# Kernel tuning notes

Measured on AMD Instinct MI355X. Metric: run time of the kernel, lower is better.

Reference implementation:

```python
"""Hybrid decoder trunk: 4 layers, each with parallel head groups (Hymba-style).

Per layer l (residual stream h: (B, S, D)):
  u = RMSNorm(h)
  z = u @ W_in[l]                     one combined projection, columns partitioned:
    HGRN2 group : q, f, i, g          (4 x 1024)
    GLA group   : q, k (2 x 512), v, r (2 x 1024), low-rank gate code (16)
  HGRN2 (8 heads, key=value dim 128): f = lb_l + (1-lb_l) sigmoid(zf),
      S_t = diag(f_t) S_{t-1} + (1-f_t) i_t^T, o_t = S_t^T q_t, per-head RMSNorm, * silu(g)
  GLA (4 heads, dk 128, dv 256): causal short conv + silu on q,k,v,
      alpha_t = sigmoid(code_t W_a + b)^(1/16), S_t = diag(alpha_t) S_{t-1} + k_t v_t^T,
      o_t = S_t^T q_t, per-head RMSNorm, * silu(r)
  h += concat(hgrn2, gla) @ W_out[l]
  h += relu(RMSNorm(h) @ W_up)^2 @ W_down
  h += sigmoid(RMSNorm(h) @ W_pg) * (p[l] @ W_pp)
Output RMSNorm(h).
Inputs: x (B,S,D), p (DEPTH,B,S,256), stacked per-layer weights, shared lower-bound logits.
Output: (B, S, D).
"""
import jax, jax.numpy as jnp
from jax import lax

D_MODEL = 2048
BATCH = 1
SEQ = 16384
DEPTH = 4

PLE_DIM = 256
D_FF = 4 * D_MODEL
MIX_WIDTH = D_MODEL
HG_WIDTH = MIX_WIDTH // 2
HG_HEAD_DIM = 128
HG_HEADS = HG_WIDTH // HG_HEAD_DIM
GLA_WIDTH = MIX_WIDTH - HG_WIDTH
GLA_HEADS = 4
GLA_DV = GLA_WIDTH // GLA_HEADS
GLA_DK = GLA_DV // 2
GLA_KEY_WIDTH = GLA_HEADS * GLA_DK
GLA_GATE_RANK = 16
GLA_GATE_NORM = 16.0
CONV_WIDTH = 4
CHUNK = 64
EPS = 1e-6

SPLIT_POINTS = (
    HG_WIDTH,
    2 * HG_WIDTH,
    3 * HG_WIDTH,
    4 * HG_WIDTH,
    4 * HG_WIDTH + GLA_KEY_WIDTH,
    4 * HG_WIDTH + 2 * GLA_KEY_WIDTH,
    4 * HG_WIDTH + 2 * GLA_KEY_WIDTH + GLA_WIDTH,
    4 * HG_WIDTH + 2 * GLA_KEY_WIDTH + 2 * GLA_WIDTH,
)
IN_WIDTH = 4 * HG_WIDTH + 2 * GLA_KEY_WIDTH + 2 * GLA_WIDTH + GLA_GATE_RANK
CONV_CH = 2 * GLA_KEY_WIDTH + GLA_WIDTH


def rmsnorm(x, g):
    xf = x.astype(jnp.float32)
    y = xf * lax.rsqrt(jnp.mean(xf * xf, axis=-1, keepdims=True) + EPS)
    return (y * g.astype(jnp.float32)).astype(x.dtype)


def head_rmsnorm(o, g):
    B, S, H, dv = o.shape
    y = o * lax.rsqrt(jnp.mean(o * o, axis=-1, keepdims=True) + EPS)
    return (y * g.astype(jnp.float32).reshape(H, dv)).reshape(B, S, H * dv)


def causal_short_conv(x, w):
    S = x.shape[1]
    xp = jnp.pad(x, ((0, 0), (CONV_WIDTH - 1, 0), (0, 0)))
    return sum(xp[:, j:j + S] * w[j] for j in range(CONV_WIDTH))


def chunked_gated_recurrence(q, k, v, log_a):
    """S_t = diag(a_t) S_{t-1} + k_t v_t^T ; o_t = S_t^T q_t, in chunkwise form.
    q, k, log_a: (B,S,H,dk); v: (B,S,H,dv). Returns (B,S,H,dv) float32."""
    B, S, H, dk = q.shape
    dv = v.shape[-1]
    n = S // CHUNK

    def to_chunks(t):
        return t.astype(jnp.float32).reshape(B, n, CHUNK, H, t.shape[-1]).transpose(1, 0, 3, 2, 4)

    qc, kc, vc, ac = to_chunks(q), to_chunks(k), to_chunks(v), to_chunks(log_a)
    causal = jnp.tril(jnp.ones((CHUNK, CHUNK), dtype=bool))[:, :, None]

    def step(state, inp):
        qi, ki, vi, ai = inp
        b = jnp.cumsum(ai, axis=2)
        diff = b[:, :, :, None, :] - b[:, :, None, :, :]
        decay = jnp.exp(jnp.where(causal, diff, -jnp.inf))
        scores = jnp.einsum('bhtc,bhsc,bhtsc->bhts', qi, ki, decay)
        o_intra = jnp.einsum('bhts,bhsv->bhtv', scores, vi)
        o_inter = jnp.einsum('bhtc,bhcv->bhtv', qi * jnp.exp(b), state)
        b_last = b[:, :, -1:, :]
        k_dec = ki * jnp.exp(b_last - b)
        new_state = jnp.exp(b_last[:, :, 0, :])[..., None] * state + jnp.einsum('bhsc,bhsv->bhcv', k_dec, vi)
        return new_state, o_intra + o_inter

    state0 = jnp.zeros((B, H, dk, dv), jnp.float32)
    _, o = lax.scan(step, state0, (qc, kc, vc, ac))
    return o.transpose(1, 0, 3, 2, 4).reshape(B, S, H, dv)


def setup_inputs(seed: int = 0) -> dict:
    key = jax.random.key(seed)
    ks = jax.random.split(key, 24)
    f32 = jnp.float32

    def nrm(k, shape, scale):
        return jax.random.normal(k, shape, f32) * scale

    def gain(k, shape):
        return 1.0 + 0.02 * jax.random.normal(k, shape, f32)

    return {
        "x": nrm(ks[0], (BATCH, SEQ, D_MODEL), 1.0),
        "p": nrm(ks[1], (DEPTH, BATCH, SEQ, PLE_DIM), 1.0),
        "g_mix": gain(ks[2], (DEPTH, D_MODEL)),
        "w_in": nrm(ks[3], (DEPTH, D_MODEL, IN_WIDTH), D_MODEL ** -0.5),
        "lb_logits": nrm(ks[4], (DEPTH, HG_WIDTH), 1.0),
        "g_hg_norm": gain(ks[5], (DEPTH, HG_WIDTH)),
        "conv_w": nrm(ks[6], (DEPTH, CONV_WIDTH, CONV_CH), CONV_WIDTH ** -0.5),
        "w_gla_gate": nrm(ks[7], (DEPTH, GLA_GATE_RANK, GLA_KEY_WIDTH), GLA_GATE_RANK ** -0.5),
        "b_gla_gate": nrm(ks[8], (DEPTH, GLA_KEY_WIDTH), 0.1),
        "g_gla_norm": gain(ks[9], (DEPTH, GLA_WIDTH)),
        "w_out": nrm(ks[10], (DEPTH, MIX_WIDTH, D_MODEL), MIX_WIDTH ** -0.5),
        "g_mlp": gain(ks[11], (DEPTH, D_MODEL)),
        "w_up": nrm(ks[12], (DEPTH, D_MODEL, D_FF), D_MODEL ** -0.5),
        "w_down": nrm(ks[13], (DEPTH, D_FF, D_MODEL), D_FF ** -0.5),
        "g_ple": gain(ks[14], (DEPTH, D_MODEL)),
        "w_pg": nrm(ks[15], (DEPTH, D_MODEL, D_MODEL), D_MODEL ** -0.5),
        "w_pp": nrm(ks[16], (DEPTH, PLE_DIM, D_MODEL), PLE_DIM ** -0.5),
        "g_final": gain(ks[17], (D_MODEL,)),
    }


def reference(x, p, g_mix, w_in, lb_logits, g_hg_norm, conv_w, w_gla_gate, b_gla_gate,
              g_gla_norm, w_out, g_mlp, w_up, w_down, g_ple, w_pg, w_pp, g_final):
    f32 = jnp.float32
    B, S, _ = x.shape
    lb_cum = jnp.cumsum(jax.nn.softmax(lb_logits.astype(f32), axis=0), axis=0)
    h = x
    for l in range(DEPTH):
        u = rmsnorm(h, g_mix[l])
        z = u @ w_in[l]
        hq, hf, hi, hg, gq, gk, gv, gr, ga = jnp.split(z, SPLIT_POINTS, axis=-1)

        lb = lb_cum[l] - lb_cum[0]
        log_f = jnp.logaddexp(jnp.log(lb), jnp.log1p(-lb) + jax.nn.log_sigmoid(hf.astype(f32)))
        k_h = -jnp.expm1(log_f)
        hs = (B, S, HG_HEADS, HG_HEAD_DIM)
        o_h = chunked_gated_recurrence(hq.reshape(hs), k_h.reshape(hs), hi.reshape(hs), log_f.reshape(hs))
        y_h = head_rmsnorm(o_h, g_hg_norm[l]) * jax.nn.silu(hg.astype(f32))

        qkv = jax.nn.silu(causal_short_conv(jnp.concatenate([gq, gk, gv], axis=-1), conv_w[l]))
        cq, ck, cv = jnp.split(qkv, (GLA_KEY_WIDTH, 2 * GLA_KEY_WIDTH), axis=-1)
        log_alpha = jax.nn.log_sigmoid((ga @ w_gla_gate[l] + b_gla_gate[l]).astype(f32)) / GLA_GATE_NORM
        ks_ = (B, S, GLA_HEADS, GLA_DK)
        o_g = chunked_gated_recurrence((cq * GLA_DK ** -0.5).reshape(ks_), ck.reshape(ks_),
                                       cv.reshape(B, S, GLA_HEADS, GLA_DV), log_alpha.reshape(ks_))
        y_g = head_rmsnorm(o_g, g_gla_norm[l]) * jax.nn.silu(gr.astype(f32))

        y = jnp.concatenate([y_h, y_g], axis=-1).astype(h.dtype)
        h = h + y @ w_out[l]

        m = rmsnorm(h, g_mlp[l]) @ w_up[l]
        h = h + jnp.square(jax.nn.relu(m)) @ w_down[l]

        gate = jax.nn.sigmoid(rmsnorm(h, g_ple[l]) @ w_pg[l])
        h = h + gate * (p[l] @ w_pp[l])
    return rmsnorm(h, g_final)
```

## Files before the change

kernel.hip:

```cpp
#include <hip/hip_runtime.h>
#include <cstdio>
#include <cstdint>

#ifndef PROBE_GEMM
#define PROBE_GEMM 0
#endif
#ifndef PROBE_MIX
#define PROBE_MIX 0
#endif
#ifndef PROBE_BAR
#define PROBE_BAR 0
#endif
#ifndef PROBE_SCAN
#define PROBE_SCAN 0
#endif
#ifndef PROBE_GEMMR
#define PROBE_GEMMR 0
#endif
#ifndef PROBE_PRO
#define PROBE_PRO 0
#endif
#ifndef PROBE_G5
#define PROBE_G5 0
#endif
// ... 30 lines not shown
    __device__ __forceinline__ void done(const Unit&) const {}
};

typedef __bf16 bf16x2_t __attribute__((ext_vector_type(2)));
typedef float f32x2_t __attribute__((ext_vector_type(2)));
__device__ __forceinline__ unsigned cvt_pk_bf16(float lo, float hi) { const f32x2_t f = {lo, hi}; const bf16x2_t b = __builtin_convertvector(f, bf16x2_t); return __builtin_bit_cast(unsigned, b); }
__device__ __forceinline__ float bf_lo(unsigned w) { return __uint_as_float(w << 16); }
__device__ __forceinline__ float bf_hi(unsigned w) { return __uint_as_float(w & 0xffff0000u); }
__device__ __forceinline__ unsigned cvt_pk_fp8x4(float a, float b, float c, float d) { int w = 0; w = __builtin_amdgcn_cvt_pk_fp8_f32(a, b, w, false); w = __builtin_amdgcn_cvt_pk_fp8_f32(c, d, w, true); return (unsigned)w; }
typedef int i32x4_t __attribute__((ext_vector_type(4)));
typedef int i32x8_t __attribute__((ext_vector_type(8)));
__device__ __forceinline__ i32x8_t cat8(bf16x8 lo, bf16x8 hi) { const i32x4_t a = __builtin_bit_cast(i32x4_t, lo), b = __builtin_bit_cast(i32x4_t, hi); return __builtin_shufflevector(a, b, 0, 1, 2, 3, 4, 5, 6, 7); }
__device__ __forceinline__ float sum_xor16(float v) { const unsigned b = __builtin_bit_cast(unsigned, v); const auto r = __builtin_amdgcn_permlane16_swap(b, b, false, false); return __builtin_bit_cast(float, (unsigned)r[0]) + __builtin_bit_cast(float, (unsigned)r[1]); }
__device__ __forceinline__ float sum_xor32(float v) { const unsigned b = __builtin_bit_cast(unsigned, v); const auto r = __builtin_amdgcn_permlane32_swap(b, b, false, false); return __builtin_bit_cast(float, (unsigned)r[0]) + __builtin_bit_cast(float, (unsigned)r[1]); }
template <int CTRL> __device__ __forceinline__ float dpp_get(float v) { return __builtin_bit_cast(float, __builtin_amdgcn_mov_dpp(__builtin_bit_cast(int, v), CTRL, 0xF, 0xF, true)); }
__device__ __forceinline__ float get_xor1(float v) { return __builtin_bit_cast(float, __builtin_amdgcn_mov_dpp(__builtin_bit_cast(int, v), 0xB1, 0xF, 0xF, true)); }
constexpr float F8_WSCALE = 64.0f;

constexpr float RMS_EPS = 1e-6f;
constexpr int DMODEL = 2048;
constexpr int NSTAT = 32;

__device__ __forceinline__ void rstd_table(const float* stats, int pm, int wid, int lane, PG8_LAS float* tab) {
    const int t = wid * 64 + lane, row = t >> 1, half = t & 1;
    const f32x4* p = (const f32x4*)(stats + (size_t)(pm * BM + row) * NSTAT + half * 16);
    const f32x4 a = p[0], b = p[1], c = p[2], d = p[3];
    float s = (((a[0] + a[1]) + (a[2] + a[3])) + ((b[0] + b[1]) + (b[2] + b[3]))) + (((c[0] + c[1]) + (c[2] + c[3])) + ((d[0] + d[1]) + (d[2] + d[3])));
    s += get_xor1(s);
    if (half == 0) tab[row] = __builtin_amdgcn_rsqf(s * (1.0f / DMODEL) + RMS_EPS);
}

__host__ __device__ __forceinline__ size_t tile_rc(int row, int col, int ld) { return (((size_t)(row >> 4) * (ld >> 5) + (col >> 5)) << 9) + (row & 15) * 32 + (col & 31); }
__device__ __forceinline__ size_t tiled_off(int row, int ldc, int pn, int wc, int bj, int fq) { return (((size_t)(row >> 4) * (ldc >> 5) + pn * 8 + wc + bj * 4) << 9) + (row & 15) * 32 + 8 * fq; }
template <int ACT, bool TILED = false> struct EpiScaleBf16 {
    static constexpr bool PERM = true, AFTER_DRAIN = false;
    bf16_t* O; int ldc; const float* stats; PG8_LAS float* tab;
    __device__ __forceinline__ void prepare(const Unit& u, int wid, int lane, int par) const { if (ACT != 2) rstd_table(stats, u.pm, wid, lane, tab + par * 256); }
    __device__ __forceinline__ void operator()(const f32x4 (&acc)[2][2][4][2], const Unit& u, int wr, int wc, int fr, int fq, int wid, int lane, int par) const {
        const int rl0 = wr * 64 + fr, col0 = u.pn * BM + wc * 32 + 8 * fq;
#pragma unroll
        for (int ai = 0; ai < 2; ++ai)
#pragma unroll
            for (int m = 0; m < 4; ++m) { const int rl = rl0 + ai * HALF + m * 16; bf16_t* rowp = O + (size_t)(u.pm * BM + rl) * ldc + col0;
                float sc = 1.0f; if (ACT != 2) sc = tab[par * 256 + rl];
#pragma unroll
                for (int bj = 0; bj < 2; ++bj) { f32x4 v0 = acc[ai][bj][m][0] * sc, v1 = acc[ai][bj][m][1] * sc;
                    if (ACT == 1) {
#pragma unroll
                        for (int j = 0; j < 4; ++j) { const float a0 = fmaxf(v0[j], 0.f), a1 = fmaxf(v1[j], 0.f); v0[j] = a0 * a0; v1[j] = a1 * a1; } }
                    u32x4 w; w.x = cvt_pk_bf16(v0[0], v0[1]); w.y = cvt_pk_bf16(v0[2], v0[3]); w.z = cvt_pk_bf16(v1[0], v1[1]); w.w = cvt_pk_bf16(v1[2], v1[3]);
                    if constexpr (TILED) {
                        const int row = u.pm * BM + rl;
                        *(u32x4*)(O + (((size_t)(row >> 4) * (ldc >> 5) + u.pn * 8 + wc + bj * 4) << 9) + (row & 15) * 32 + 8 * fq) = w;
                    } else *(u32x4*)(rowp + bj * HALF) = w; } }
    }
};

template <int MODE> struct EpiResidual {
    static constexpr bool PERM = true, AFTER_DRAIN = false;
    const bf16_t* hin; bf16_t* hout; float* stats_out; const float* stats_in; const bf16_t* pp; int ldc; PG8_LAS float* tab; unsigned char* h8;
    __device__ __forceinline__ void prepare(const Unit& u, int wid, int lane, int par) const { if (MODE == 1) rstd_table(stats_in, u.pm, wid, lane, tab + par * 256); }
    __device__ __forceinline__ void operator()(const f32x4 (&acc)[2][2][4][2], const Unit& u, int wr, int wc, int fr, int fq, int wid, int lane, int par) const {
        const int rl0 = wr * 64 + fr, col0 = u.pn * BM + wc * 32 + 8 * fq;
#pragma unroll
        for (int ai = 0; ai < 2; ++ai) {
            u32x4 hv[4][2], pw[4][2];
#pragma unroll
            for (int m = 0; m < 4; ++m) { const size_t off = (size_t)(u.pm * BM + rl0 + ai * HALF + m * 16) * ldc + col0;
#pragma unroll
                for (int bj = 0; bj < 2; ++bj) { hv[m][bj] = *(const u32x4*)(hin + tiled_off(u.pm * BM + rl0 + ai * HALF + m * 16, ldc, u.pn, wc, bj, fq)); if (MODE == 1) pw[m][bj] = *(const u32x4*)(pp + tiled_off(u.pm * BM + rl0 + ai * HALF + m * 16, ldc, u.pn, wc, bj, fq)); } }
#pragma unroll
            for (int m = 0; m < 4; ++m) { const int rl = rl0 + ai * HALF + m * 16, row = u.pm * BM + rl; const size_t off = (size_t)row * ldc + col0; float ss = 0.f;
                float sc2 = 0.f; if (MODE == 1) sc2 = tab[par * 256 + rl] * (-1.4426950408889634f / F8_WSCALE);
#pragma unroll
                for (int bj = 0; bj < 2; ++bj) {
                    f32x4 v0 = acc[ai][bj][m][0], v1 = acc[ai][bj][m][1];
                    if (MODE == 1) {
                        const u32x4 q = pw[m][bj];
                        const float pv[8] = {bf_lo(q.x), bf_hi(q.x), bf_lo(q.y), bf_hi(q.y), bf_lo(q.z), bf_hi(q.z), bf_lo(q.w), bf_hi(q.w)};
#pragma unroll
                        for (int j = 0; j < 4; ++j) {
                            const float g0 = __builtin_amdgcn_rcpf(1.0f + __builtin_amdgcn_exp2f(v0[j] * sc2)), g1 = __builtin_amdgcn_rcpf(1.0f + __builtin_amdgcn_exp2f(v1[j] * sc2));
                            v0[j] = g0 * pv[j]; v1[j] = g1 * pv[4 + j]; }
                    }
                    const u32x4 h = hv[m][bj];
                    v0 = v0 + (f32x4){bf_lo(h.x), bf_hi(h.x), bf_lo(h.y), bf_hi(h.y)}; v1 = v1 + (f32x4){bf_lo(h.z), bf_hi(h.z), bf_lo(h.w), bf_hi(h.w)};
                    u32x4 w; w.x = cvt_pk_bf16(v0[0], v0[1]); w.y = cvt_pk_bf16(v0[2], v0[3]); w.z = cvt_pk_bf16(v1[0], v1[1]); w.w = cvt_pk_bf16(v1[2], v1[3]);
                    *(u32x4*)(hout + tiled_off(row, ldc, u.pn, wc, bj, fq)) = w;
                    if (MODE == 2) { u32x2 w8; w8.x = cvt_pk_fp8x4(v0[0], v0[1], v0[2], v0[3]); w8.y = cvt_pk_fp8x4(v1[0], v1[1], v1[2], v1[3]); const int bc = u.pn * BM + bj * HALF + wc * 32 + 8 * fq;
                        *(u32x2*)(h8 + ((((size_t)(row >> 4) * (ldc >> 6)) + (bc >> 6)) << 10) + (row & 15) * 64 + (bc & 63)) = w8; }
                    ss += (v0[0] * v0[0] + v0[1] * v0[1]) + (v0[2] * v0[2] + v0[3] * v0[3]) + (v1[0] * v1[0] + v1[1] * v1[1]) + (v1[2] * v1[2] + v1[3] * v1[3]);
                }
                ss = sum_xor16(ss); ss = sum_xor32(ss);
                if (fq == 0) stats_out[(size_t)row * NSTAT + u.pn * 4 + wc] = ss;
            }
            asm volatile("" ::: "memory");
        }
    }
};

struct EpiNull { static constexpr bool PERM = true, AFTER_DRAIN = false;
    __device__ __forceinline__ void prepare(const Unit&, int, int, int) const {}
    __device__ __forceinline__ void operator()(const f32x4 (&acc)[2][2][4][2], const Unit&, int, int, int, int, int, int, int) const {
#pragma unroll
        for (int a = 0; a < 2; ++a)
#pragma unroll
            for (int b = 0; b < 2; ++b)
#pragma unroll
                for (int m = 0; m < 4; ++m)
#pragma unroll
                    for (int n = 0; n < 2; ++n) asm volatile("" :: "v"(acc[a][b][m][n])); } };
__device__ __forceinline__ int fresh_lane() { int l; asm volatile("v_mbcnt_lo_u32_b32 %0, -1, 0\n\tv_mbcnt_hi_u32_b32 %0, -1, %0" : "=v"(l)); return l; }
template <class Epi, class Sched, bool ALIGN_EPI = false, bool SP2 = false, bool FP8 = false, bool ATILED = false, bool BTILED = true>
__device__ __forceinline__ void gemm_phase(PG8_LAS unsigned char* lds, const int wid_in, const Gemm g, const Sched& S, const Epi& E) {
    int wid = wid_in; asm volatile("" : "+s"(wid));
    const int lane = fresh_lane(), tid = wid * 64 + lane, wr = wid >> 2, wc = wid & 3, fr = lane & 15, fq = lane >> 4;
    const int K = g.K, nt = K / BK;
    unsigned voffA[2], voffB[2];
#pragma unroll
    for (int i = 0; i < 2; ++i) { int R, C; stage_rc(tid * 16 + i * 8192, R, C); const int Rb = Epi::PERM ? ((R & ~31) + perm32(R & 31)) : R;
        voffA[i] = ATILED ? (unsigned)((((R >> 4) * (K >> 5) + (C >> 5)) << 10) + (R & 15) * 64 + (C & 31) * 2) : (unsigned)(R * K + C) * 2u; voffB[i] = BTILED ? (unsigned)((((R >> 4) * (K >> 5) + (C >> 5)) << 10) + (R & 15) * 64 + (C & 31) * 2) : (unsigned)(Rb * K + C) * 2u; }
    const size_t kstep = (size_t)(BK * 2);
    const size_t kstepA = ATILED ? (size_t)2048 : kstep;
    const size_t kstepB = BTILED ? (size_t)2048 : kstep;
    const size_t hstep = (size_t)HALF * K * 2;
    const size_t tstep = 2 * hstep;
    const unsigned ldsw = (unsigned)wid * 1024u;
    const int aoff = lds_byte(wr * 64 + fr, fq * 8), boff = lds_byte(wc * 32 + fr, fq * 8);
#define PG8_SA(b, h) (((b) * 2 + (h)) * HTB)
#define PG8_SB(b, h) ((4 + (b) * 2 + (h)) * HTB)
#define PG8_STAGE(bufoff, gbase, voff) do { _Pragma("unroll") for (int _i = 0; _i < 2; ++_i) { unsigned _vo = (voff)[_i]; if constexpr (FP8) asm volatile("" : "+v"(_vo));    \
        __builtin_amdgcn_global_load_lds((const unsigned*)((const char*)(gbase) + _vo), (PG8_LAS unsigned*)(lds + (bufoff) + ldsw + _i * 8192), 16, 0, 0); } } while (0)
#define PG8_LDA(dst, b, h) do { _Pragma("unroll") for (int m = 0; m < 4; ++m) _Pragma("unroll") for (int k = 0; k < 2; ++k) dst[m][k] = *(const PG8_LAS bf16x8*)(lds + PG8_SA(b, h) + aoff + m * 2048 + k * 1024); } while (0)
#define PG8_LDB(dst, b, h) do { _Pragma("unroll") for (int n = 0; n < 2; ++n) _Pragma("unroll") for (int k = 0; k < 2; ++k) dst[n][k] = *(const PG8_LAS bf16x8*)(lds + PG8_SB(b, h) + boff + n * 2048 + k * 1024); } while (0)
#define PG8_MMA(ai, bj, At, Bt) do { __builtin_amdgcn_s_setprio(1); _Pragma("unroll") for (int m = 0; m < 4; ++m) _Pragma("unroll") for (int n = 0; n < 2; ++n) { \
        if constexpr (FP8) acc[ai][bj][m][n] = __builtin_amdgcn_mfma_scale_f32_16x16x128_f8f6f4(cat8(Bt[n][0], Bt[n][1]), cat8(At[m][0], At[m][1]), acc[ai][bj][m][n], 0, 0, 0, 0, 0, 0);   \
        else { _Pragma("unroll") for (int k = 0; k < 2; ++k) acc[ai][bj][m][n] = __builtin_amdgcn_mfma_f32_16x16x32_bf16(Bt[n][k], At[m][k], acc[ai][bj][m][n], 0, 0, 0); } } \
        __builtin_amdgcn_s_setprio(0); } while (0)
#define PG8_WAIT_V(n) asm volatile("s_waitcnt vmcnt(" #n ")" ::: "memory")
#define PG8_WAIT_L(n) asm volatile("s_waitcnt lgkmcnt(" #n ")" ::: "memory")
#define PG8_BAR __builtin_amdgcn_s_barrier()
#define PG8_SCHED __builtin_amdgcn_sched_barrier(0)
    Unit cur, nxt; int ui = 0;
    if (!S.next(0, cur)) return;
    f32x4 acc[2][2][4][2];
#pragma unroll
    for (int a = 0; a < 2; ++a)
#pragma unroll
        for (int b = 0; b < 2; ++b)
#pragma unroll
            for (int m = 0; m < 4; ++m)
#pragma unroll
                for (int n = 0; n < 2; ++n) acc[a][b][m][n] = (f32x4){0.f, 0.f, 0.f, 0.f};
    bf16x8 At[4][2], B0[2][2], B1[2][2];
    const char* cA = (const char*)g.A + (size_t)cur.pm * tstep; const char* cB = (const char*)g.Bt + (size_t)cur.pn * tstep;
    S.a_ready(cur);
    if constexpr (SP2) {
        PG8_STAGE(PG8_SB(0, 0), cB, voffB); PG8_STAGE(PG8_SB(0, 1), cB + hstep, voffB); PG8_STAGE(PG8_SA(0, 0), cA, voffA); PG8_STAGE(PG8_SA(0, 1), cA + hstep, voffA);
        E.prepare(cur, wid, lane, 0);
        if (wr == 1) PG8_BAR;
        PG8_WAIT_V(2); PG8_BAR;
        PG8_STAGE(PG8_SB(1, 0), cB + kstepB, voffB); PG8_STAGE(PG8_SA(1, 0), cA + kstepA, voffA); PG8_STAGE(PG8_SB(1, 1), cB + hstep + kstepB, voffB);
        PG8_WAIT_V(6); PG8_BAR;
    } else {
        PG8_STAGE(PG8_SB(0, 0), cB, voffB); PG8_STAGE(PG8_SA(0, 0), cA, voffA); PG8_STAGE(PG8_SB(0, 1), cB + hstep, voffB); PG8_STAGE(PG8_SA(0, 1), cA + hstep, voffA);
        E.prepare(cur, wid, lane, 0);
        if (wr == 1) PG8_BAR;
        PG8_WAIT_V(4); PG8_BAR;
        PG8_STAGE(PG8_SB(1, 0), cB + kstepB, voffB); PG8_STAGE(PG8_SA(1, 0), cA + kstepA, voffA); PG8_STAGE(PG8_SB(1, 1), cB + hstep + kstepB, voffB);
        PG8_WAIT_V(6); PG8_BAR;
    }
    for (;;) {
        const bool has_next = S.next(ui + 1, nxt);
        const char* nA = has_next ? (const char*)g.A + (size_t)nxt.pm * tstep : cA; const char* nB = has_next ? (const char*)g.Bt + (size_t)nxt.pn * tstep : cB;
#pragma unroll 1
        for (int t = 0; t < nt; t += 2) {
            const bool last = (t == nt - 2);
            const char* a1 = cA + (size_t)(t + 1) * kstepA;
            const char* a2 = last ? nA : cA + (size_t)(t + 2) * kstepA; const char* b2 = last ? nB : cB + (size_t)(t + 2) * kstepB;
            const char* a3 = a2 + kstepA; const char* b3 = b2 + kstepB;
            if (last && has_next) S.a_ready(nxt);
            if constexpr (SP2) {
            PG8_LDB(B0, 0, 0); PG8_LDB(B1, 0, 1); PG8_SCHED; PG8_LDA(At, 0, 0); PG8_STAGE(PG8_SA(1, 1), a1 + hstep, voffA);
            PG8_WAIT_V(8); PG8_WAIT_L(0); PG8_BAR; PG8_MMA(0, 0, At, B0); PG8_MMA(0, 1, At, B1); PG8_BAR; PG8_SCHED;
            PG8_LDA(At, 0, 1); PG8_STAGE(PG8_SB(0, 0), b2, voffB); PG8_STAGE(PG8_SB(0, 1), b2 + hstep, voffB); PG8_STAGE(PG8_SA(0, 0), a2, voffA);
            PG8_WAIT_V(8); PG8_WAIT_L(0); PG8_BAR; PG8_MMA(1, 0, At, B0); PG8_MMA(1, 1, At, B1); PG8_BAR; PG8_SCHED;
            PG8_LDB(B0, 1, 0); PG8_LDB(B1, 1, 1); PG8_SCHED; PG8_LDA(At, 1, 0); PG8_STAGE(PG8_SA(0, 1), a2 + hstep, voffA);
            PG8_WAIT_V(8); PG8_WAIT_L(0); PG8_BAR; PG8_MMA(0, 0, At, B0); PG8_MMA(0, 1, At, B1); PG8_BAR; PG8_SCHED;
            PG8_LDA(At, 1, 1); PG8_STAGE(PG8_SB(1, 0), b3, voffB); PG8_STAGE(PG8_SB(1, 1), b3 + hstep, voffB); PG8_STAGE(PG8_SA(1, 0), a3, voffA);
            PG8_WAIT_V(8); PG8_WAIT_L(0); PG8_BAR; PG8_MMA(1, 0, At, B0); PG8_MMA(1, 1, At, B1); PG8_BAR; PG8_SCHED;
            } else {
            PG8_LDB(B0, 0, 0); PG8_SCHED; PG8_LDA(At, 0, 0); PG8_STAGE(PG8_SA(1, 1), a1 + hstep, voffA);
            PG8_WAIT_L(8); PG8_BAR; PG8_WAIT_L(0); PG8_MMA(0, 0, At, B0); PG8_BAR; PG8_SCHED;
            PG8_LDB(B1, 0, 1); PG8_STAGE(PG8_SB(0, 0), b2, voffB);
            PG8_BAR; PG8_WAIT_L(0); PG8_MMA(0, 1, At, B1); PG8_BAR;
            PG8_LDA(At, 0, 1); PG8_STAGE(PG8_SA(0, 0), a2, voffA);
            PG8_BAR; PG8_WAIT_L(0); PG8_MMA(1, 0, At, B0); PG8_BAR; PG8_SCHED;
            PG8_STAGE(PG8_SB(0, 1), b2 + hstep, voffB);
            PG8_WAIT_V(6); PG8_BAR; PG8_MMA(1, 1, At, B1); PG8_BAR;
            PG8_LDB(B0, 1, 0); PG8_SCHED; PG8_LDA(At, 1, 0); PG8_STAGE(PG8_SA(0, 1), a2 + hstep, voffA);
            PG8_WAIT_L(8); PG8_BAR; PG8_WAIT_L(0); PG8_MMA(0, 0, At, B0); PG8_BAR; PG8_SCHED;
            PG8_LDB(B1, 1, 1); PG8_STAGE(PG8_SB(1, 0), b3, voffB);
            PG8_BAR; PG8_WAIT_L(0); PG8_MMA(0, 1, At, B1); PG8_BAR;
            PG8_LDA(At, 1, 1); PG8_STAGE(PG8_SA(1, 0), a3, voffA);
            PG8_BAR; PG8_WAIT_L(0); PG8_MMA(1, 0, At, B0); PG8_BAR; PG8_SCHED;
            PG8_STAGE(PG8_SB(1, 1), b3 + hstep, voffB);
            PG8_WAIT_V(6); PG8_BAR; PG8_MMA(1, 1, At, B1); PG8_BAR;
            }
        }
        if constexpr (ALIGN_EPI) { if (wr == 0) PG8_BAR; }
        { const int l2 = fresh_lane(); E(acc, cur, wr, wc, l2 & 15, l2 >> 4, wid, l2, ui & 1); } S.done(cur);
        if (!has_next) break;
#pragma unroll
        for (int a = 0; a < 2; ++a)
#pragma unroll
            for (int b = 0; b < 2; ++b)
#pragma unroll
                for (int m = 0; m < 4; ++m)
#pragma unroll
                    for (int n = 0; n < 2; ++n) acc[a][b][m][n] = (f32x4){0.f, 0.f, 0.f, 0.f};
        cur = nxt; cA = nA; cB = nB; ++ui;
        if constexpr (ALIGN_EPI) { if (wr == 1) PG8_BAR; }
        { const int l3 = fresh_lane(); E.prepare(cur, wid, l3, ui & 1); }
    }
    PG8_WAIT_V(0);
    if constexpr (!ALIGN_EPI) { if (wr == 0) PG8_BAR; }
    PG8_BAR;
#undef PG8_SA
#undef PG8_SB
#undef PG8_STAGE
#undef PG8_LDA
#undef PG8_LDB
#undef PG8_MMA
// ... 150 lines not shown
                *(GAS v2u*)((unsigned char*)WT + (((size_t)(q >> 4) * (K >> 6) + (k0 >> 6)) << 10) + (q & 15) * 64 + 8 * k8) = o8;
            } else {
                v4u o; o.x = pg8::cvt_pk_bf16(s[0 * 68], s[1 * 68]); o.y = pg8::cvt_pk_bf16(s[2 * 68], s[3 * 68]); o.z = pg8::cvt_pk_bf16(s[4 * 68], s[5 * 68]); o.w = pg8::cvt_pk_bf16(s[6 * 68], s[7 * 68]);
                *(GAS v4u*)(WT + (((size_t)(q >> 4) * (K >> 5) + (k0 >> 5) + ksub) << 9) + (q & 15) * 32 + 8 * kp) = o; } }
    } else {
    const int c = lane & 7;
    #pragma unroll
        for (int j = 0; j < 8; ++j) { const int n = (lane >> 3) + 8 * j; const LAS float* s = scr + (8 * c) * 68 + (n ^ (c << 2));
            if constexpr (F8) {
                v2u o8; o8.x = pg8::cvt_pk_fp8x4(s[0 * 68], s[1 * 68], s[2 * 68], s[3 * 68]); o8.y = pg8::cvt_pk_fp8x4(s[4 * 68], s[5 * 68], s[6 * 68], s[7 * 68]);
                if (n < ncols) *(GAS v2u*)((unsigned char*)WT + (size_t)(nrow0 + n) * K + k0 + 8 * c) = o8; continue; }
            v4u o; o.x = pg8::cvt_pk_bf16(s[0 * 68], s[1 * 68]); o.y = pg8::cvt_pk_bf16(s[2 * 68], s[3 * 68]); o.z = pg8::cvt_pk_bf16(s[4 * 68], s[5 * 68]); o.w = pg8::cvt_pk_bf16(s[6 * 68], s[7 * 68]);
            if (n < ncols) *(GAS v4u*)(WT + (size_t)(nrow0 + n) * K + k0 + 8 * c) = o; }
}
    LDS_WAIT(); asm volatile("" ::: "memory");
}

__device__ __forceinline__ void prologue(const Args& a, Frame& F) {
    LAS float* scr = (LAS float*)(F.lds + RING_OFF + F.wave * 17408);
    constexpr int I_IN = 32 * 112, I_GA = 32, I_OUT = 32 * 32, I_UP = 32 * 128, I_DN = 128 * 32, I_PG = 32 * 32, I_PP = 4 * 32;
    constexpr int I_LAYER = I_IN + I_GA + I_OUT + I_UP + I_DN + I_PG + I_PP;
    for (int it = F.gw; it < DEPTH * I_LAYER; it += F.NGW) {
        const int l = it / I_LAYER; int r = it % I_LAYER;
        unsigned char* wl = a.ws + WS_W + (size_t)l * W_LAYER;
        if (r < I_IN) { const int kb = r / 112, nb = r % 112; transpose_item(a.w_in + (size_t)l * D * INW, INW, 64 * kb, 64 * nb, 64, (bf16*)(wl + WO_IN), D, 64 * nb, a.g_mix + l * D, scr, F.lane); continue; } r -= I_IN;
        if (r < I_GA) { transpose_item<false, false>(a.w_in + (size_t)l * D * INW, INW, 64 * r, ZW, 16, (bf16*)(wl + WO_GA), D, 0, a.g_mix + l * D, scr, F.lane); continue; } r -= I_GA;
        if (r < I_OUT) { const int kb = r / 32, nb = r % 32; transpose_item(a.w_out + (size_t)l * D * D, D, 64 * kb, 64 * nb, 64, (bf16*)(wl + WO_OUT), D, 64 * nb, nullptr, scr, F.lane); continue; } r -= I_OUT;
        if (r < I_UP) { const int kb = r / 128, nb = r % 128; transpose_item(a.w_up + (size_t)l * D * FF, FF, 64 * kb, 64 * nb, 64, (bf16*)(wl + WO_UP), D, 64 * nb, a.g_mlp + l * D, scr, F.lane); continue; } r -= I_UP;
        if (r < I_DN) { const int kb = r / 32, nb = r % 32; transpose_item(a.w_down + (size_t)l * FF * D, D, 64 * kb, 64 * nb, 64, (bf16*)(wl + WO_DN), FF, 64 * nb, nullptr, scr, F.lane); continue; } r -= I_DN;
        if (r < I_PG) { const int kb = r / 32, nb = r % 32; transpose_item<true>(a.w_pg + (size_t)l * D * D, D, 64 * kb, 64 * nb, 64, (bf16*)(wl + WO_PG), D, 64 * nb, a.g_ple + l * D, scr, F.lane); continue; } r -= I_PG;
        { const int kb = r / 32, nb = r % 32; transpose_item(a.w_pp + (size_t)l * PLE * D, D, 64 * kb, 64 * nb, 64, (bf16*)(wl + WO_PP), PLE, 64 * nb, nullptr, scr, F.lane); }
    }
    bf16* hb = (bf16*)(a.ws + WS_HBA); float* st = (float*)(a.ws + WS_STATS);
    LAS unsigned char* xb = F.lds + RING_OFF;
    __syncthreads();
    for (int g = blockIdx.x; g < M / 16; g += F.G) {
        f32x4 v[2][8];
#pragma unroll
        for (int r = 0; r < 2; ++r) { const GAS f32x4* xr = (const GAS f32x4*)(a.x + (size_t)(g * 16 + 2 * F.wave + r) * D) + F.lane;
#pragma unroll
            for (int j = 0; j < 8; ++j) v[r][j] = xr[64 * j]; }
#pragma unroll
        for (int r = 0; r < 2; ++r) { const int lr = 2 * F.wave + r, m = g * 16 + lr; float s = 0.f;
#pragma unroll
            for (int j = 0; j < 8; ++j) { const f32x4 q = v[r][j]; s += (q.x * q.x + q.y * q.y) + (q.z * q.z + q.w * q.w); v2u w; w.x = pg8::cvt_pk_bf16(q.x, q.y); w.y = pg8::cvt_pk_bf16(q.z, q.w);
                *(LAS v2u*)(xb + lr * 4160 + (F.lane + 64 * j) * 8) = w; }
            s = wave_sum(s);
            if (F.lane < 32) st[(size_t)m * 32 + F.lane] = (F.lane == 0) ? s : 0.f; }
        __syncthreads();
#pragma unroll
        for (int k = 0; k < 8; ++k) { const int sub = F.wave * 8 + k;
            const v4u w = *(const LAS v4u*)(xb + (F.lane >> 2) * 4160 + (sub * 32 + (F.lane & 3) * 8) * 2);
            *(GAS v4u*)(hb + (((size_t)g * (D >> 5) + sub) << 9) + F.lane * 8) = w; }
        __syncthreads();
    }
}

__device__ __forceinline__ void ga_phase(const Args& a, Frame& F, const bf16* hb, const bf16* wga, const float* stats, float* GA) {
    typedef short bf16x8g __attribute__((ext_vector_type(8)));
    const int fr = F.lane & 15, fq = F.lane >> 4, tl = F.wave & 3, kh = F.wave >> 2;
    LAS f32x4* part = (LAS f32x4*)(F.lds);
    for (int t = blockIdx.x * 4 + tl; t < M / 16; t += F.G * 4) {
        const int row0 = t * 16;
        const bf16* ap = hb + pg8::tile_rc(row0 + fr, kh * (D / 2) + fq * 8, D);
        const bf16* bp = wga + (size_t)fr * D + kh * (D / 2) + fq * 8;
        f32x4 acc = {0.f, 0.f, 0.f, 0.f};
#pragma unroll 8
        for (int kk = 0; kk < D / 64; ++kk) {
            const bf16x8g av = *(const bf16x8g*)(ap + kk * 512), bv = *(const bf16x8g*)(bp + kk * 32);
            acc = __builtin_amdgcn_mfma_f32_16x16x32_bf16(av, bv, acc, 0, 0, 0); }
        if (kh == 1) part[tl * 64 + F.lane] = acc;
        __syncthreads();
        if (kh == 0) {
            acc = acc + part[tl * 64 + F.lane];
            const f32x4* sp = (const f32x4*)(stats + (size_t)(row0 + fr) * 32 + fq * 8); const f32x4 s0 = sp[0], s1 = sp[1];
            float sv = ((s0[0] + s0[1]) + (s0[2] + s0[3])) + ((s1[0] + s1[1]) + (s1[2] + s1[3]));
            sv = pg8::sum_xor16(sv); sv = pg8::sum_xor32(sv);
            const float rstd = __builtin_amdgcn_rsqf(sv * (1.0f / D) + EPS);
#pragma unroll
            for (int i = 0; i < 4; ++i) GA[(size_t)(row0 + 4 * fq + i) * GRANK + fr] = acc[i] * __builtin_bit_cast(float, __builtin_amdgcn_ds_bpermute((4 * fq + i) * 4, __builtin_bit_cast(int, rstd)));
        }
        __syncthreads();
    }
}

__device__ __forceinline__ void pb_phase(const Args& a, Frame& F, int l) {
    const GAS f32x4* src = (const GAS f32x4*)(a.p + (size_t)l * M * PLE); GAS v2u* dst = (GAS v2u*)(a.ws + WS_PB);
// ... 468 lines not shown
#define PH_PTRS() GAS unsigned char* wsg_ = (GAS unsigned char*)args.ws; asm volatile("" : "+s"(wsg_)); unsigned char* ws = (unsigned char*)wsg_;     \
    float* const st_mix = (float*)(ws + WS_STATS); float* const st_mlp = (float*)(ws + WS_STATS + STATS_BYTES); float* const st_ple = (float*)(ws + WS_STATS + 2 * STATS_BYTES); \
    bf16* const Z = (bf16*)(ws + WS_UNION + UO_Z); bf16* const ABUF = (bf16*)(ws + WS_UNION + UO_A); bf16* const PP = (bf16*)(ws + WS_UNION + UO_PP); unsigned char* const H8 = ws + WS_UNION + UO_H8; \
    float* const GA = (float*)(ws + WS_GA); bf16* const PB = (bf16*)(ws + WS_PB); \
    bf16* const SB = (bf16*)(ws + WS_UNION + UO_S); bf16* const SSUP = (bf16*)(ws + WS_UNION + UO_SSUP); float* const DSUP = (float*)(ws + WS_DEC); \
    bf16* const hb = (bf16*)(ws + ((l & 1) ? WS_HBB : WS_HBA)); bf16* const yb = (bf16*)(ws + ((l & 1) ? WS_HBA : WS_HBB)); \
    unsigned char* const wl = ws + WS_W + (size_t)l * W_LAYER; \
    (void)H8; (void)st_mix; (void)st_mlp; (void)st_ple; (void)Z; (void)ABUF; (void)PP; (void)GA; (void)PB; (void)SB; (void)SSUP; (void)DSUP; (void)hb; (void)yb; (void)wl;

#pragma unroll 1
    for (int l = 0; l < DEPTH; ++l) {
        const int pbase = 1 + l * PH_PER_LAYER;

        if (IN(pbase + 0)) { PH_PTRS();
            pg8::Gemm g{hb, (const bf16*)(wl + WO_IN), M, ZW, D}; pg8::StaticOrder S; S.init(M, ZW, (int)gridDim.x, fresh_bx());
            pg8::EpiScaleBf16<0, true> E{Z, ZW, st_mix, RTAB};
            for (int pr_ = 0; pr_ < PROBE_GEMM; ++pr_) { pg8::EpiNull EN; pg8::gemm_phase<pg8::EpiNull, pg8::StaticOrder, PG8_ALIGN, PG8_SP2>(ldsb + RING_OFF, wave_s, g, S, EN); }
            for (int pq_ = 0; pq_ <= PROBE_GEMMR; ++pq_) pg8::gemm_phase<pg8::EpiScaleBf16<0, true>, pg8::StaticOrder, PG8_ALIGN, PG8_SP2, false, true>(ldsb + RING_OFF, wave_s, g, S, E);
            { MKFRAME(); ga_phase(args, F, hb, (const bf16*)(wl + WO_GA), st_mix, GA); }
            SEAM(pbase + 0);
        }
        if (IN(pbase + 1)) { PH_PTRS(); { MKFRAME(); pb_phase(args, F, l); } for (int pr_ = 0; pr_ <= PROBE_MIX; ++pr_) mx::mix_phase<false>(args, ldsb, wave_s, l, Z, GA, SB, SSUP, DSUP, yb); SEAM(pbase + 1); }
        if (IN(pbase + 2)) { PH_PTRS(); mx::scan_phase(wave_s, SSUP, DSUP); SEAM(pbase + 2); }
        if (IN(pbase + 3)) { PH_PTRS(); for (int pr_ = 0; pr_ <= PROBE_MIX; ++pr_) mx::mix_phase<true>(args, ldsb, wave_s, l, Z, GA, SB, SSUP, DSUP, yb); SEAM(pbase + 3); }
        if (IN(pbase + 4)) { PH_PTRS();
            pg8::Gemm g{yb, (const bf16*)(wl + WO_OUT), M, D, D}; pg8::StaticOrder S; S.init(M, D, (int)gridDim.x, fresh_bx());
            pg8::EpiResidual<0> E{hb, hb, st_mlp, nullptr, nullptr, D, RTAB, nullptr};
            for (int pr_ = 0; pr_ < PROBE_GEMM; ++pr_) { pg8::EpiNull EN; pg8::gemm_phase<pg8::EpiNull, pg8::StaticOrder, PG8_ALIGN, PG8_SP2>(ldsb + RING_OFF, wave_s, g, S, EN); }
            pg8::gemm_phase<pg8::EpiResidual<0>, pg8::StaticOrder, PG8_ALIGN, PG8_SP2, false, true>(ldsb + RING_OFF, wave_s, g, S, E);
            SEAM(pbase + 4);
        }
        if (IN(pbase + 5)) { PH_PTRS();
            { pg8::Gemm g{hb, (const bf16*)(wl + WO_UP), M, FF, D}; pg8::StaticOrder S; S.init(M, FF, (int)gridDim.x, fresh_bx());
              pg8::EpiScaleBf16<1, true> E{ABUF, FF, st_mlp, RTAB};
              for (int pr_ = 0; pr_ < PROBE_GEMM; ++pr_) { pg8::EpiNull EN; pg8::gemm_phase<pg8::EpiNull, pg8::StaticOrder, PG8_ALIGN, PG8_SP2>(ldsb + RING_OFF, wave_s, g, S, EN); }
            for (int pq_ = 0; pq_ <= PROBE_GEMMR; ++pq_) pg8::gemm_phase<pg8::EpiScaleBf16<1, true>, pg8::StaticOrder, PG8_ALIGN, PG8_SP2, false, true>(ldsb + RING_OFF, wave_s, g, S, E); }
            SEAM(pbase + 5);
        }
        if (IN(pbase + 6)) { PH_PTRS();
            pg8::Gemm g{ABUF, (const bf16*)(wl + WO_DN), M, D, FF}; pg8::StaticOrder S; S.init(M, D, (int)gridDim.x, fresh_bx(), 4);
            pg8::EpiResidual<2> E{hb, hb, st_ple, nullptr, nullptr, D, RTAB, H8};
            for (int pr_ = 0; pr_ < PROBE_GEMM; ++pr_) { pg8::EpiNull EN; pg8::gemm_phase<pg8::EpiNull, pg8::StaticOrder, PG8_ALIGN, PG8_SP2>(ldsb + RING_OFF, wave_s, g, S, EN); }
            pg8::gemm_phase<pg8::EpiResidual<2>, pg8::StaticOrder, PG8_ALIGN, PG8_SP2, false, true>(ldsb + RING_OFF, wave_s, g, S, E);
            SEAM(pbase + 6);
        }
        if (IN(pbase + 7)) { PH_PTRS();
            { pg8::Gemm g{PB, (const bf16*)(wl + WO_PP), M, D, PLE}; pg8::StaticOrder S; S.init(M, D, (int)gridDim.x, fresh_bx());
              pg8::EpiScaleBf16<2, true> E{PP, D, nullptr, RTAB};
              for (int pr_ = 0; pr_ < PROBE_GEMM; ++pr_) { pg8::EpiNull EN; pg8::gemm_phase<pg8::EpiNull, pg8::StaticOrder, PG8_ALIGN, PG8_SP2>(ldsb + RING_OFF, wave_s, g, S, EN); }
            for (int pq_ = 0; pq_ <= PROBE_GEMMR; ++pq_) pg8::gemm_phase<pg8::EpiScaleBf16<2, true>, pg8::StaticOrder, PG8_ALIGN, PG8_SP2>(ldsb + RING_OFF, wave_s, g, S, E); }
            pg8::Gemm g{(const bf16*)H8, (const bf16*)(wl + WO_PG), M, D, D / 2}; pg8::StaticOrder S; S.init(M, D, (int)gridDim.x, fresh_bx());
            pg8::EpiResidual<1> E{hb, yb, st_mix, st_ple, PP, D, RTAB, nullptr};
            for (int pr_ = 0; pr_ < PROBE_GEMM; ++pr_) { pg8::EpiNull EN; pg8::gemm_phase<pg8::EpiNull, pg8::StaticOrder, PG8_ALIGN, PG8_SP2, true>(ldsb + RING_OFF, wave_s, g, S, EN); }
            int np5_ = PROBE_G5 + 1; asm volatile("" : "+s"(np5_));
#pragma unroll 1
            for (int pq_ = 0; pq_ < np5_; ++pq_) pg8::gemm_phase<pg8::EpiResidual<1>, pg8::StaticOrder, PG8_ALIGN, PG8_SP2, true, true>(ldsb + RING_OFF, wave_s, g, S, E);
            SEAM(pbase + 7);
        }
    }
    if (IN(N_PHASES - 1)) { const int l = DEPTH; PH_PTRS(); MKFRAME(); final_norm(args, F, st_mix, hb); }

#undef IN
#undef SEAM
}

extern "C" void kernel_launch(void* const* d_in, const int* in_sizes, int n_in, void* d_out, int out_size, void* d_ws, size_t ws_size, hipStream_t stream) {
    static int grid = 0;
    if (grid == 0) {
        if (n_in != 18 || out_size != M * D || ws_size < WS_END) { fprintf(stderr, "kernel_launch: unexpected shapes (n_in %d out %d ws %zu, need %zu); nothing launched\n", n_in, out_size, ws_size, (size_t)WS_END); grid = -1; return; }
        int dev = 0, cus = 0, per_cu = 0;
        if (hipGetDevice(&dev) != hipSuccess || hipDeviceGetAttribute(&cus, hipDeviceAttributeMultiprocessorCount, dev) != hipSuccess) { grid = -1; return; }
        if (hipFuncSetAttribute((const void*)hyb_fwd, hipFuncAttributeMaxDynamicSharedMemorySize, LDS_BYTES) != hipSuccess) { fprintf(stderr, "kernel_launch: hipFuncSetAttribute failed\n"); grid = -1; return; }
        if (hipOccupancyMaxActiveBlocksPerMultiprocessor(&per_cu, (const void*)hyb_fwd, NWAVES * 64, LDS_BYTES) != hipSuccess || per_cu < 1) { fprintf(stderr, "kernel_launch: occupancy query says %d\n", per_cu); }
        (void)hipGetLastError();
        grid = cus;
    }
// ... 14 lines not shown
```

Before: 7.420 ms.

## Store MLP activation in block-tiled layout and rewrite input staging

```diff
diff --git a/kernel.hip b/kernel.hip
--- a/kernel.hip
+++ b/kernel.hip
@@ -86,7 +86,7 @@
 
 __host__ __device__ __forceinline__ size_t tile_rc(int row, int col, int ld) { return (((size_t)(row >> 4) * (ld >> 5) + (col >> 5)) << 9) + (row & 15) * 32 + (col & 31); }
 __device__ __forceinline__ size_t tiled_off(int row, int ldc, int pn, int wc, int bj, int fq) { return (((size_t)(row >> 4) * (ldc >> 5) + pn * 8 + wc + bj * 4) << 9) + (row & 15) * 32 + 8 * fq; }
-template <int ACT, bool TILED = false> struct EpiScaleBf16 {
+template <int ACT, bool TILED = false, bool BLK = false> struct EpiScaleBf16 {
     static constexpr bool PERM = true, AFTER_DRAIN = false;
     bf16_t* O; int ldc; const float* stats; PG8_LAS float* tab;
     __device__ __forceinline__ void prepare(const Unit& u, int wid, int lane, int par) const { if (ACT != 2) rstd_table(stats, u.pm, wid, lane, tab + par * 256); }
@@ -105,7 +105,8 @@
                     u32x4 w; w.x = cvt_pk_bf16(v0[0], v0[1]); w.y = cvt_pk_bf16(v0[2], v0[3]); w.z = cvt_pk_bf16(v1[0], v1[1]); w.w = cvt_pk_bf16(v1[2], v1[3]);
                     if constexpr (TILED) {
                         const int row = u.pm * BM + rl;
-                        *(u32x4*)(O + (((size_t)(row >> 4) * (ldc >> 5) + u.pn * 8 + wc + bj * 4) << 9) + (row & 15) * 32 + 8 * fq) = w;
+                        if constexpr (BLK) *(u32x4*)(O + (((((size_t)u.pm * (ldc >> 8) + u.pn) * 16 + ((row >> 4) & 15)) * 8 + wc + bj * 4) << 9) + (row & 15) * 32 + 8 * fq) = w;
+                        else *(u32x4*)(O + (((size_t)(row >> 4) * (ldc >> 5) + u.pn * 8 + wc + bj * 4) << 9) + (row & 15) * 32 + 8 * fq) = w;
                     } else *(u32x4*)(rowp + bj * HALF) = w; } }
     }
 };
@@ -165,7 +166,7 @@
 #pragma unroll
                     for (int n = 0; n < 2; ++n) asm volatile("" :: "v"(acc[a][b][m][n])); } };
 __device__ __forceinline__ int fresh_lane() { int l; asm volatile("v_mbcnt_lo_u32_b32 %0, -1, 0\n\tv_mbcnt_hi_u32_b32 %0, -1, %0" : "=v"(l)); return l; }
-template <class Epi, class Sched, bool ALIGN_EPI = false, bool SP2 = false, bool FP8 = false, bool ATILED = false, bool BTILED = true>
+template <class Epi, class Sched, bool ALIGN_EPI = false, bool SP2 = false, bool FP8 = false, bool ATILED = false, bool BTILED = true, bool ABLK = false>
 __device__ __forceinline__ void gemm_phase(PG8_LAS unsigned char* lds, const int wid_in, const Gemm g, const Sched& S, const Epi& E) {
     int wid = wid_in; asm volatile("" : "+s"(wid));
     const int lane = fresh_lane(), tid = wid * 64 + lane, wr = wid >> 2, wc = wid & 3, fr = lane & 15, fq = lane >> 4;
@@ -173,11 +174,12 @@
     unsigned voffA[2], voffB[2];
 #pragma unroll
     for (int i = 0; i < 2; ++i) { int R, C; stage_rc(tid * 16 + i * 8192, R, C); const int Rb = Epi::PERM ? ((R & ~31) + perm32(R & 31)) : R;
-        voffA[i] = ATILED ? (unsigned)((((R >> 4) * (K >> 5) + (C >> 5)) << 10) + (R & 15) * 64 + (C & 31) * 2) : (unsigned)(R * K + C) * 2u; voffB[i] = BTILED ? (unsigned)((((R >> 4) * (K >> 5) + (C >> 5)) << 10) + (R & 15) * 64 + (C & 31) * 2) : (unsigned)(Rb * K + C) * 2u; }
+        voffA[i] = ABLK ? (unsigned)((((R >> 4) * 8 + (C >> 5)) << 10) + (R & 15) * 64 + (C & 31) * 2) : ATILED ? (unsigned)((((R >> 4) * (K >> 5) + (C >> 5)) << 10) + (R & 15) * 64 + (C & 31) * 2) : (unsigned)(R * K + C) * 2u; voffB[i] = BTILED ? (unsigned)((((R >> 4) * (K >> 5) + (C >> 5)) << 10) + (R & 15) * 64 + (C & 31) * 2) : (unsigned)(Rb * K + C) * 2u; }
     const size_t kstep = (size_t)(BK * 2);
     const size_t kstepA = ATILED ? (size_t)2048 : kstep;
     const size_t kstepB = BTILED ? (size_t)2048 : kstep;
     const size_t hstep = (size_t)HALF * K * 2;
+    const size_t hstepA = ABLK ? (size_t)65536 : hstep;
     const size_t tstep = 2 * hstep;
     const unsigned ldsw = (unsigned)wid * 1024u;
     const int aoff = lds_byte(wr * 64 + fr, fq * 8), boff = lds_byte(wc * 32 + fr, fq * 8);
@@ -210,14 +212,14 @@
     const char* cA = (const char*)g.A + (size_t)cur.pm * tstep; const char* cB = (const char*)g.Bt + (size_t)cur.pn * tstep;
     S.a_ready(cur);
     if constexpr (SP2) {
-        PG8_STAGE(PG8_SB(0, 0), cB, voffB); PG8_STAGE(PG8_SB(0, 1), cB + hstep, voffB); PG8_STAGE(PG8_SA(0, 0), cA, voffA); PG8_STAGE(PG8_SA(0, 1), cA + hstep, voffA);
+        PG8_STAGE(PG8_SB(0, 0), cB, voffB); PG8_STAGE(PG8_SB(0, 1), cB + hstep, voffB); PG8_STAGE(PG8_SA(0, 0), cA, voffA); PG8_STAGE(PG8_SA(0, 1), cA + hstepA, voffA);
         E.prepare(cur, wid, lane, 0);
         if (wr == 1) PG8_BAR;
         PG8_WAIT_V(2); PG8_BAR;
         PG8_STAGE(PG8_SB(1, 0), cB + kstepB, voffB); PG8_STAGE(PG8_SA(1, 0), cA + kstepA, voffA); PG8_STAGE(PG8_SB(1, 1), cB + hstep + kstepB, voffB);
         PG8_WAIT_V(6); PG8_BAR;
     } else {
-        PG8_STAGE(PG8_SB(0, 0), cB, voffB); PG8_STAGE(PG8_SA(0, 0), cA, voffA); PG8_STAGE(PG8_SB(0, 1), cB + hstep, voffB); PG8_STAGE(PG8_SA(0, 1), cA + hstep, voffA);
+        PG8_STAGE(PG8_SB(0, 0), cB, voffB); PG8_STAGE(PG8_SA(0, 0), cA, voffA); PG8_STAGE(PG8_SB(0, 1), cB + hstep, voffB); PG8_STAGE(PG8_SA(0, 1), cA + hstepA, voffA);
         E.prepare(cur, wid, lane, 0);
         if (wr == 1) PG8_BAR;
         PG8_WAIT_V(4); PG8_BAR;
@@ -230,21 +232,21 @@
 #pragma unroll 1
         for (int t = 0; t < nt; t += 2) {
             const bool last = (t == nt - 2);
-            const char* a1 = cA + (size_t)(t + 1) * kstepA;
-            const char* a2 = last ? nA : cA + (size_t)(t + 2) * kstepA; const char* b2 = last ? nB : cB + (size_t)(t + 2) * kstepB;
+            const char* a1 = ABLK ? cA + (size_t)(t >> 2) * 131072 + (size_t)((t & 3) + 1) * 2048 : cA + (size_t)(t + 1) * kstepA;
+            const char* a2 = last ? nA : (ABLK ? cA + (size_t)((t + 2) >> 2) * 131072 + (size_t)((t + 2) & 3) * 2048 : cA + (size_t)(t + 2) * kstepA); const char* b2 = last ? nB : cB + (size_t)(t + 2) * kstepB;
             const char* a3 = a2 + kstepA; const char* b3 = b2 + kstepB;
             if (last && has_next) S.a_ready(nxt);
             if constexpr (SP2) {
-            PG8_LDB(B0, 0, 0); PG8_LDB(B1, 0, 1); PG8_SCHED; PG8_LDA(At, 0, 0); PG8_STAGE(PG8_SA(1, 1), a1 + hstep, voffA);
+            PG8_LDB(B0, 0, 0); PG8_LDB(B1, 0, 1); PG8_SCHED; PG8_LDA(At, 0, 0); PG8_STAGE(PG8_SA(1, 1), a1 + hstepA, voffA);
             PG8_WAIT_V(8); PG8_WAIT_L(0); PG8_BAR; PG8_MMA(0, 0, At, B0); PG8_MMA(0, 1, At, B1); PG8_BAR; PG8_SCHED;
             PG8_LDA(At, 0, 1); PG8_STAGE(PG8_SB(0, 0), b2, voffB); PG8_STAGE(PG8_SB(0, 1), b2 + hstep, voffB); PG8_STAGE(PG8_SA(0, 0), a2, voffA);
             PG8_WAIT_V(8); PG8_WAIT_L(0); PG8_BAR; PG8_MMA(1, 0, At, B0); PG8_MMA(1, 1, At, B1); PG8_BAR; PG8_SCHED;
-            PG8_LDB(B0, 1, 0); PG8_LDB(B1, 1, 1); PG8_SCHED; PG8_LDA(At, 1, 0); PG8_STAGE(PG8_SA(0, 1), a2 + hstep, voffA);
+            PG8_LDB(B0, 1, 0); PG8_LDB(B1, 1, 1); PG8_SCHED; PG8_LDA(At, 1, 0); PG8_STAGE(PG8_SA(0, 1), a2 + hstepA, voffA);
             PG8_WAIT_V(8); PG8_WAIT_L(0); PG8_BAR; PG8_MMA(0, 0, At, B0); PG8_MMA(0, 1, At, B1); PG8_BAR; PG8_SCHED;
             PG8_LDA(At, 1, 1); PG8_STAGE(PG8_SB(1, 0), b3, voffB); PG8_STAGE(PG8_SB(1, 1), b3 + hstep, voffB); PG8_STAGE(PG8_SA(1, 0), a3, voffA);
             PG8_WAIT_V(8); PG8_WAIT_L(0); PG8_BAR; PG8_MMA(1, 0, At, B0); PG8_MMA(1, 1, At, B1); PG8_BAR; PG8_SCHED;
             } else {
-            PG8_LDB(B0, 0, 0); PG8_SCHED; PG8_LDA(At, 0, 0); PG8_STAGE(PG8_SA(1, 1), a1 + hstep, voffA);
+            PG8_LDB(B0, 0, 0); PG8_SCHED; PG8_LDA(At, 0, 0); PG8_STAGE(PG8_SA(1, 1), a1 + hstepA, voffA);
             PG8_WAIT_L(8); PG8_BAR; PG8_WAIT_L(0); PG8_MMA(0, 0, At, B0); PG8_BAR; PG8_SCHED;
             PG8_LDB(B1, 0, 1); PG8_STAGE(PG8_SB(0, 0), b2, voffB);
             PG8_BAR; PG8_WAIT_L(0); PG8_MMA(0, 1, At, B1); PG8_BAR;
@@ -252,7 +254,7 @@
             PG8_BAR; PG8_WAIT_L(0); PG8_MMA(1, 0, At, B0); PG8_BAR; PG8_SCHED;
             PG8_STAGE(PG8_SB(0, 1), b2 + hstep, voffB);
             PG8_WAIT_V(6); PG8_BAR; PG8_MMA(1, 1, At, B1); PG8_BAR;
-            PG8_LDB(B0, 1, 0); PG8_SCHED; PG8_LDA(At, 1, 0); PG8_STAGE(PG8_SA(0, 1), a2 + hstep, voffA);
+            PG8_LDB(B0, 1, 0); PG8_SCHED; PG8_LDA(At, 1, 0); PG8_STAGE(PG8_SA(0, 1), a2 + hstepA, voffA);
             PG8_WAIT_L(8); PG8_BAR; PG8_WAIT_L(0); PG8_MMA(0, 0, At, B0); PG8_BAR; PG8_SCHED;
             PG8_LDB(B1, 1, 1); PG8_STAGE(PG8_SB(1, 0), b3, voffB);
             PG8_BAR; PG8_WAIT_L(0); PG8_MMA(0, 1, At, B1); PG8_BAR;
@@ -469,27 +471,18 @@
         { const int kb = r / 32, nb = r % 32; transpose_item(a.w_pp + (size_t)l * PLE * D, D, 64 * kb, 64 * nb, 64, (bf16*)(wl + WO_PP), PLE, 64 * nb, nullptr, scr, F.lane); }
     }
     bf16* hb = (bf16*)(a.ws + WS_HBA); float* st = (float*)(a.ws + WS_STATS);
-    LAS unsigned char* xb = F.lds + RING_OFF;
-    __syncthreads();
-    for (int g = blockIdx.x; g < M / 16; g += F.G) {
+    for (int m0 = F.gw; m0 < M; m0 += 2 * F.NGW) {
         f32x4 v[2][8];
 #pragma unroll
-        for (int r = 0; r < 2; ++r) { const GAS f32x4* xr = (const GAS f32x4*)(a.x + (size_t)(g * 16 + 2 * F.wave + r) * D) + F.lane;
-#pragma unroll
-            for (int j = 0; j < 8; ++j) v[r][j] = xr[64 * j]; }
-#pragma unroll
-        for (int r = 0; r < 2; ++r) { const int lr = 2 * F.wave + r, m = g * 16 + lr; float s = 0.f;
-#pragma unroll
-            for (int j = 0; j < 8; ++j) { const f32x4 q = v[r][j]; s += (q.x * q.x + q.y * q.y) + (q.z * q.z + q.w * q.w); v2u w; w.x = pg8::cvt_pk_bf16(q.x, q.y); w.y = pg8::cvt_pk_bf16(q.z, q.w);
-                *(LAS v2u*)(xb + lr * 4160 + (F.lane + 64 * j) * 8) = w; }
+        for (int r = 0; r < 2; ++r) { const int m = m0 + r * F.NGW; if (m < M) { const GAS f32x4* xr = (const GAS f32x4*)(a.x + (size_t)m * D) + F.lane;
+#pragma unroll
+            for (int j = 0; j < 8; ++j) v[r][j] = xr[64 * j]; } }
+#pragma unroll
+        for (int r = 0; r < 2; ++r) { const int m = m0 + r * F.NGW; if (m < M) { float s = 0.f;
+#pragma unroll
+            for (int j = 0; j < 8; ++j) { const f32x4 q = v[r][j]; s += (q.x * q.x + q.y * q.y) + (q.z * q.z + q.w * q.w); v2u w; w.x = pg8::cvt_pk_bf16(q.x, q.y); w.y = pg8::cvt_pk_bf16(q.z, q.w); *(GAS v2u*)(hb + pg8::tile_rc(m, 4 * (F.lane + 64 * j), D)) = w; }
             s = wave_sum(s);
-            if (F.lane < 32) st[(size_t)m * 32 + F.lane] = (F.lane == 0) ? s : 0.f; }
-        __syncthreads();
-#pragma unroll
-        for (int k = 0; k < 8; ++k) { const int sub = F.wave * 8 + k;
-            const v4u w = *(const LAS v4u*)(xb + (F.lane >> 2) * 4160 + (sub * 32 + (F.lane & 3) * 8) * 2);
-            *(GAS v4u*)(hb + (((size_t)g * (D >> 5) + sub) << 9) + F.lane * 8) = w; }
-        __syncthreads();
+            if (F.lane < 32) st[(size_t)m * 32 + F.lane] = (F.lane == 0) ? s : 0.f; } }
     }
 }
 
@@ -1024,16 +1017,16 @@
         }
         if (IN(pbase + 5)) { PH_PTRS();
             { pg8::Gemm g{hb, (const bf16*)(wl + WO_UP), M, FF, D}; pg8::StaticOrder S; S.init(M, FF, (int)gridDim.x, fresh_bx());
-              pg8::EpiScaleBf16<1, true> E{ABUF, FF, st_mlp, RTAB};
+              pg8::EpiScaleBf16<1, true, true> E{ABUF, FF, st_mlp, RTAB};
               for (int pr_ = 0; pr_ < PROBE_GEMM; ++pr_) { pg8::EpiNull EN; pg8::gemm_phase<pg8::EpiNull, pg8::StaticOrder, PG8_ALIGN, PG8_SP2>(ldsb + RING_OFF, wave_s, g, S, EN); }
-            for (int pq_ = 0; pq_ <= PROBE_GEMMR; ++pq_) pg8::gemm_phase<pg8::EpiScaleBf16<1, true>, pg8::StaticOrder, PG8_ALIGN, PG8_SP2, false, true>(ldsb + RING_OFF, wave_s, g, S, E); }
+            for (int pq_ = 0; pq_ <= PROBE_GEMMR; ++pq_) pg8::gemm_phase<pg8::EpiScaleBf16<1, true, true>, pg8::StaticOrder, PG8_ALIGN, PG8_SP2, false, true>(ldsb + RING_OFF, wave_s, g, S, E); }
             SEAM(pbase + 5);
         }
         if (IN(pbase + 6)) { PH_PTRS();
             pg8::Gemm g{ABUF, (const bf16*)(wl + WO_DN), M, D, FF}; pg8::StaticOrder S; S.init(M, D, (int)gridDim.x, fresh_bx(), 4);
             pg8::EpiResidual<2> E{hb, hb, st_ple, nullptr, nullptr, D, RTAB, H8};
             for (int pr_ = 0; pr_ < PROBE_GEMM; ++pr_) { pg8::EpiNull EN; pg8::gemm_phase<pg8::EpiNull, pg8::StaticOrder, PG8_ALIGN, PG8_SP2>(ldsb + RING_OFF, wave_s, g, S, EN); }
-            pg8::gemm_phase<pg8::EpiResidual<2>, pg8::StaticOrder, PG8_ALIGN, PG8_SP2, false, true>(ldsb + RING_OFF, wave_s, g, S, E);
+            pg8::gemm_phase<pg8::EpiResidual<2>, pg8::StaticOrder, PG8_ALIGN, PG8_SP2, false, true, true, true>(ldsb + RING_OFF, wave_s, g, S, E);
             SEAM(pbase + 6);
         }
         if (IN(pbase + 7)) { PH_PTRS();
```

New measurement: 7.409 ms. No clear change (-0.1%).
